# Optimization experiments

Hardware: AMD Instinct MI355X
Metric: run time of the kernel (lower is better)

## Reference

```python
"""Two-layer chunk-causal hybrid encoder trunk with interleaved token mixers.

Layer i uses token mixer (i mod 2): even layers use an S5-style diagonal complex state-space
layer, odd layers use gated linear attention (GLA, chunked). Every layer is followed by a
squared-ReLU MLP. Every sub-layer is pre-RMSNormed and adaLN-modulated (shift, scale, gate)
by a per-sequence conditioning vector c. A final RMSNorm is applied at the end.

Inputs:  x (BATCH, SEQ, D_MODEL) float32, c (BATCH, D_MODEL) float32, plus parameters.
Output:  (BATCH, SEQ, D_MODEL)
"""
import math
import jax, jax.numpy as jnp
from jax import lax

D_MODEL = 1024
BATCH = 4
SEQ = 4096
DEPTH = 2

CHUNK = 64
N_MIXERS = 2
N_S5 = (DEPTH + 1) // 2
N_GLA = DEPTH // 2
S5_GROUP = 16
S5_GROUPS = D_MODEL // S5_GROUP
S5_STATE = 64
DT_MIN = 1e-3
DT_MAX = 1e-1
GLA_HEADS = 4
GLA_QK = D_MODEL // 2
GLA_DK = GLA_QK // GLA_HEADS
GLA_DV = D_MODEL // GLA_HEADS
GLA_GATE_RANK = 16
GLA_GATE_TAU = 16.0
GLA_IN = 2 * GLA_QK + D_MODEL + GLA_GATE_RANK + D_MODEL
D_FF = 4 * D_MODEL
EPS = 1e-6


def rmsnorm(x, g):
    xf = x.astype(jnp.float32)
    y = xf * lax.rsqrt(jnp.mean(xf * xf, axis=-1, keepdims=True) + EPS) * g.astype(jnp.float32)
    return y.astype(x.dtype)


def modulate(h, shift, scale):
    return h * (1.0 + scale[:, None, :]) + shift[:, None, :]


def s5_mixer(u, a_re, a_im, log_dt, b_re, b_im, c_re, c_im, d_skip, w_glu):
    """u: (B, L, D). Groups of 16 channels drive a 64-dim complex diagonal state (ZOH)."""
    bsz, seq, _ = u.shape
    f32 = jnp.float32
    uf = u.astype(f32).reshape(bsz, seq, S5_GROUPS, S5_GROUP)
    dt = jnp.exp(log_dt.astype(f32))[:, None]
    ar = a_re.astype(f32)
    ai = a_im.astype(f32)
    mag = jnp.exp(ar * dt)
    ph = ai * dt
    lb_re = mag * jnp.cos(ph)
    lb_im = mag * jnp.sin(ph)
    den = ar * ar + ai * ai
    nr = lb_re - 1.0
    ni = lb_im
    f_re = (nr * ar + ni * ai) / den
    f_im = (ni * ar - nr * ai) / den
    br = b_re.astype(f32)
    bi = b_im.astype(f32)
    bb_re = f_re[..., None] * br - f_im[..., None] * bi
    bb_im = f_re[..., None] * bi + f_im[..., None] * br
    bu_re = jnp.einsum('blgh,gph->blgp', uf, bb_re)
    bu_im = jnp.einsum('blgh,gph->blgp', uf, bb_im)
    la_re = jnp.broadcast_to(lb_re, bu_re.shape)
    la_im = jnp.broadcast_to(lb_im, bu_im.shape)

    def combine(left, right):
        a1r, a1i, b1r, b1i = left
        a2r, a2i, b2r, b2i = right
        return (a2r * a1r - a2i * a1i,
                a2r * a1i + a2i * a1r,
                a2r * b1r - a2i * b1i + b2r,
                a2r * b1i + a2i * b1r + b2i)

    _, _, xr, xi = lax.associative_scan(combine, (la_re, la_im, bu_re, bu_im), axis=1)
    y = (jnp.einsum('blgp,ghp->blgh', xr, c_re.astype(f32))
         - jnp.einsum('blgp,ghp->blgh', xi, c_im.astype(f32))
         + d_skip.astype(f32).reshape(S5_GROUPS, S5_GROUP) * uf)
    z = jax.nn.gelu(y.reshape(bsz, seq, D_MODEL)).astype(u.dtype)
    val, gate = jnp.split(z @ w_glu, 2, axis=-1)
    return val * jax.nn.sigmoid(gate)


def gla_mixer(h, w_in, w_gate2, b_gate, g_norm, w_out):
    """Chunk-causal gated linear attention. Each frame reads the gated state at the end of its chunk."""
    bsz, seq, _ = h.shape
    n = seq // CHUNK
    f32 = jnp.float32
    proj = h @ w_in
    q, k, v, glr, r = jnp.split(
        proj, [GLA_QK, 2 * GLA_QK, 2 * GLA_QK + D_MODEL, 2 * GLA_QK + D_MODEL + GLA_GATE_RANK], axis=-1)
    log_a = jax.nn.log_sigmoid((glr @ w_gate2 + b_gate).astype(f32)) / GLA_GATE_TAU

    def heads(t, dh):
        return t.reshape(bsz, n, CHUNK, GLA_HEADS, dh).transpose(0, 3, 1, 2, 4).astype(f32)

    q = heads(q, GLA_DK) * (GLA_DK ** -0.5)
    k = heads(k, GLA_DK)
    v = heads(v, GLA_DV)
    gc = jnp.cumsum(heads(log_a, GLA_DK), axis=3)
    g_end = gc[:, :, :, -1:, :]
    k_dec = k * jnp.exp(g_end - gc)
    scores = jnp.einsum('bhncd,bhnsd->bhncs', q, k_dec)
    o_intra = jnp.einsum('bhncs,bhnse->bhnce', scores, v)
    kv = jnp.einsum('bhnsd,bhnse->bhnde', k_dec, v)
    decay = jnp.exp(g_end[:, :, :, 0, :])

    def step(state, inp):
        kv_c, dec_c = inp
        return dec_c[..., None] * state + kv_c, state

    s0 = jnp.zeros((bsz, GLA_HEADS, GLA_DK, GLA_DV), f32)
    _, s_prev = lax.scan(step, s0, (kv.transpose(2, 0, 1, 3, 4), decay.transpose(2, 0, 1, 3)))
    s_prev = s_prev.transpose(1, 2, 0, 3, 4)
    o_inter = jnp.einsum('bhncd,bhnde->bhnce', q * jnp.exp(g_end), s_prev)
    o = o_intra + o_inter
    o = o * lax.rsqrt(jnp.mean(o * o, axis=-1, keepdims=True) + EPS)
    o = o.transpose(0, 2, 3, 1, 4).reshape(bsz, seq, D_MODEL) * g_norm.astype(f32)
    o = o.astype(h.dtype) * jax.nn.silu(r)
    return o @ w_out


def sqrelu_mlp(h, w1, w2):
    a = jax.nn.relu(h @ w1)
    return (a * a) @ w2


def setup_inputs(seed: int = 0) -> dict:
    key = jax.random.key(seed)
    ks = jax.random.split(key, 24)
    f32 = jnp.float32
    nrm = lambda k, shape, s: jax.random.normal(k, shape, f32) * s
    x = jax.random.normal(ks[0], (BATCH, SEQ, D_MODEL), f32)
    c = jax.random.normal(ks[1], (BATCH, D_MODEL), f32)
    w_ada = nrm(ks[2], (DEPTH, D_MODEL, 6 * D_MODEL), 0.5 * D_MODEL ** -0.5)
    b_ada = nrm(ks[3], (DEPTH, 6 * D_MODEL), 0.02)
    norm_mix = 1.0 + nrm(ks[4], (DEPTH, D_MODEL), 0.02)
    norm_mlp = 1.0 + nrm(ks[5], (DEPTH, D_MODEL), 0.02)
    n_idx = jnp.arange(S5_STATE, dtype=f32)
    s5_a_re = -0.5 * jnp.exp(nrm(ks[6], (N_S5, S5_GROUPS, S5_STATE), 0.05))
    s5_a_im = math.pi * n_idx + nrm(ks[7], (N_S5, S5_GROUPS, S5_STATE), 0.05)
    s5_log_dt = jax.random.uniform(ks[8], (N_S5, S5_GROUPS), f32, math.log(DT_MIN), math.log(DT_MAX))
    s5_b_re = nrm(ks[9], (N_S5, S5_GROUPS, S5_STATE, S5_GROUP), (2.0 * S5_GROUP) ** -0.5)
    s5_b_im = nrm(ks[10], (N_S5, S5_GROUPS, S5_STATE, S5_GROUP), (2.0 * S5_GROUP) ** -0.5)
    s5_c_re = nrm(ks[11], (N_S5, S5_GROUPS, S5_GROUP, S5_STATE), S5_STATE ** -0.5)
    s5_c_im = nrm(ks[12], (N_S5, S5_GROUPS, S5_GROUP, S5_STATE), S5_STATE ** -0.5)
    s5_d = nrm(ks[13], (N_S5, D_MODEL), 1.0)
    s5_w_glu = nrm(ks[14], (N_S5, D_MODEL, 2 * D_MODEL), D_MODEL ** -0.5)
    gla_w_in = nrm(ks[15], (N_GLA, D_MODEL, GLA_IN), D_MODEL ** -0.5)
    gla_w_gate2 = nrm(ks[16], (N_GLA, GLA_GATE_RANK, GLA_QK), GLA_GATE_RANK ** -0.5)
    gla_b_gate = nrm(ks[17], (N_GLA, GLA_QK), 0.1)
    gla_g_norm = 1.0 + nrm(ks[18], (N_GLA, D_MODEL), 0.02)
    gla_w_out = nrm(ks[19], (N_GLA, D_MODEL, D_MODEL), D_MODEL ** -0.5)
    w_ff1 = nrm(ks[20], (DEPTH, D_MODEL, D_FF), D_MODEL ** -0.5)
    w_ff2 = nrm(ks[21], (DEPTH, D_FF, D_MODEL), D_FF ** -0.5)
    norm_final = 1.0 + nrm(ks[22], (D_MODEL,), 0.02)
    return {"x": x, "c": c, "w_ada": w_ada, "b_ada": b_ada, "norm_mix": norm_mix, "norm_mlp": norm_mlp,
            "s5_a_re": s5_a_re, "s5_a_im": s5_a_im, "s5_log_dt": s5_log_dt, "s5_b_re": s5_b_re,
            "s5_b_im": s5_b_im, "s5_c_re": s5_c_re, "s5_c_im": s5_c_im, "s5_d": s5_d, "s5_w_glu": s5_w_glu,
            "gla_w_in": gla_w_in, "gla_w_gate2": gla_w_gate2, "gla_b_gate": gla_b_gate,
            "gla_g_norm": gla_g_norm, "gla_w_out": gla_w_out, "w_ff1": w_ff1, "w_ff2": w_ff2,
            "norm_final": norm_final}


def reference(x, c, w_ada, b_ada, norm_mix, norm_mlp, s5_a_re, s5_a_im, s5_log_dt, s5_b_re, s5_b_im,
              s5_c_re, s5_c_im, s5_d, s5_w_glu, gla_w_in, gla_w_gate2, gla_b_gate, gla_g_norm, gla_w_out,
              w_ff1, w_ff2, norm_final):
    cs = jax.nn.silu(c)
    for i in range(DEPTH):
        mod = cs @ w_ada[i] + b_ada[i]
        sh1, sc1, gt1, sh2, sc2, gt2 = jnp.split(mod, 6, axis=-1)
        h = modulate(rmsnorm(x, norm_mix[i]), sh1, sc1)
        j = i // N_MIXERS
        if i % N_MIXERS == 0:
            y = s5_mixer(h, s5_a_re[j], s5_a_im[j], s5_log_dt[j], s5_b_re[j], s5_b_im[j],
                         s5_c_re[j], s5_c_im[j], s5_d[j], s5_w_glu[j])
        else:
            y = gla_mixer(h, gla_w_in[j], gla_w_gate2[j], gla_b_gate[j], gla_g_norm[j], gla_w_out[j])
        x = x + gt1[:, None, :] * y
        h = modulate(rmsnorm(x, norm_mlp[i]), sh2, sc2)
        x = x + gt2[:, None, :] * sqrelu_mlp(h, w_ff1[i], w_ff2[i])
    return rmsnorm(x, norm_final)
```

## Files before the change

kernel.hip:

```cpp
#include <hip/hip_runtime.h>
#include <cstdio>
#include <cstdint>
#include <math.h>

#define LAS __attribute__((address_space(3)))
#define GAS __attribute__((address_space(1)))
typedef unsigned short bf16_t;
typedef short bf16x8 __attribute__((ext_vector_type(8)));
typedef float f32x4 __attribute__((ext_vector_type(4)));
typedef float f32x2 __attribute__((ext_vector_type(2)));
typedef unsigned u32x4 __attribute__((ext_vector_type(4)));
typedef unsigned u32x2 __attribute__((ext_vector_type(2)));

constexpr int NB = 4, SEQ = 4096, D = 1024, T = NB * SEQ;
constexpr int G = 64, P = 64, HG = 16;
constexpr int QC = 16, NCH = SEQ / QC, BC = NB * NCH;
constexpr int UK = QC * HG, UA = UK + 2 * P;
constexpr int NH = 4, DK = 128, DV = 256, QKW = 512, RANK = 16, GIN = 3088, DFF = 4096, CH = 64;
constexpr int NQKVR = 3072;
constexpr float EPS = 1e-6f;

constexpr size_t MiB = 1u << 20;
constexpr size_t WS_CTL = 0, CTL_ZERO_BYTES = 1 * MiB;
constexpr size_t WS_MOD = 1 * MiB;
// ... 324 lines not shown
            KK[idx] = s; }
        __syncthreads();
        for (int pc = F.tid; pc < 64 * 48; pc += NTHR) { const int row = 64 * qt + pc / 48, q = pc % 48, j = row >> 4, hh = row & 15; float v[8];
            if (q < 32) { const int s = q >> 1, h0 = (q & 1) * 8;
#pragma unroll
                for (int e = 0; e < 8; ++e) { float x = (j >= s) ? KK[((j - s) * 16 + hh) * 16 + h0 + e] : 0.f; if (s == j && hh == h0 + e) x += dsk[g * HG + hh]; v[e] = x; } }
            else {
#pragma unroll
                for (int e = 0; e < 8; ++e) { const int pcol = (q - 32) * 8 + e, p = pcol & 63; const float cr = CC[(hh * 64 + p) * 2], ci = CC[(hh * 64 + p) * 2 + 1], lr = LAMP[((j + 1) * 64 + p) * 2], li = LAMP[((j + 1) * 64 + p) * 2 + 1];
                    v[e] = pcol < 64 ? (cr * lr - ci * li) : -(cr * li + ci * lr); } }
            u32x4 o; o.x = pk2(v[0], v[1]); o.y = pk2(v[2], v[3]); o.z = pk2(v[4], v[5]); o.w = pk2(v[6], v[7]);
            *(GAS u32x4*)(TT + ((size_t)g * 256 + row) * UA + q * 8) = o; }
        for (int pc = F.tid; pc < 32 * 32; pc += NTHR) { const int row = 32 * qt + (pc >> 5), q = pc & 31, p = row & 63, s = q >> 1, h0 = (q & 1) * 8; float v[8];
            const float lr = LAMP[((15 - s) * 64 + p) * 2], li = LAMP[((15 - s) * 64 + p) * 2 + 1];
#pragma unroll
            for (int e = 0; e < 8; ++e) { const float br = BB[(p * 16 + h0 + e) * 2], bi = BB[(p * 16 + h0 + e) * 2 + 1]; v[e] = row < 64 ? (lr * br - li * bi) : (lr * bi + li * br); }
            u32x4 o; o.x = pk2(v[0], v[1]); o.y = pk2(v[2], v[3]); o.z = pk2(v[4], v[5]); o.w = pk2(v[6], v[7]);
            *(GAS u32x4*)(WST + ((size_t)g * 128 + row) * UK + q * 8) = o; }
    }
    __syncthreads();
}

__device__ __forceinline__ void normmod_row(const float* xrow, const float* nw, const float* sh, const float* sc, int lane, f32x4 (&v)[4]) {
    const GAS f32x4* xr = (const GAS f32x4*)xrow + lane; float s = 0.f;
#pragma unroll
    for (int j = 0; j < 4; ++j) { v[j] = xr[64 * j]; s += (v[j].x * v[j].x + v[j].y * v[j].y) + (v[j].z * v[j].z + v[j].w * v[j].w); }
    const float rstd = 1.0f / sqrtf(wave_sum(s) * (1.f / D) + EPS);
#pragma unroll
    for (int j = 0; j < 4; ++j) { const f32x4 w = ((const GAS f32x4*)nw)[lane + 64 * j]; v[j] = v[j] * rstd * w;
        if (sc) { const f32x4 a = ((const GAS f32x4*)sc)[lane + 64 * j], b = ((const GAS f32x4*)sh)[lane + 64 * j]; v[j] = v[j] * (1.f + a) + b; } }
}
__device__ __forceinline__ void phase_upass(Frame& F) {
    const float* x = F.in[0]; const float* nw = F.in[4]; const float* mod = (const float*)(F.ws + WS_MOD); bf16_t* UAUG = (bf16_t*)(F.ws + WS_UAUG);
    const int gw = F.bid * NWAVES + F.wave, NGW = F.G * NWAVES;
    for (int m = gw; m < T; m += NGW) {
        const int b = m / SEQ, tt = m % SEQ, c = tt / QC, s = tt % QC; const float* mb = mod + (size_t)b * 6 * D;
        f32x4 v[4]; normmod_row(x + (size_t)m * D, nw, mb, mb + D, F.lane, v);
#pragma unroll
        for (int j = 0; j < 4; ++j) { const int g = (F.lane >> 2) + 16 * j, h0 = 4 * (F.lane & 3);
            u32x2 o; o.x = pk2(v[j].x, v[j].y); o.y = pk2(v[j].z, v[j].w);
            *(GAS u32x2*)(UAUG + ((size_t)g * BC + b * NCH + c) * UA + s * 16 + h0) = o; }
    }
}
template <bool WITH_GLR>
__device__ __forceinline__ void phase_normmod(Frame& F, const float* nw, const float* mod_l  , int sh_idx) {
    const float* X = F.out; bf16_t* H = (bf16_t*)(F.ws + WS_H); float* GLR = (float*)(F.ws + WS_GLR); const float* w_in = F.in[15];
    const int gw = F.bid * NWAVES + F.wave, NGW = F.G * NWAVES;
    LAS float* wg = (LAS float*)F.lds;
    if constexpr (WITH_GLR) {
        for (int i = F.tid; i < D * RANK; i += NTHR) { const int k = i >> 4, r = i & 15; wg[r * D + k] = w_in[(size_t)k * GIN + 2048 + r]; }
        __syncthreads();
    }
    for (int m = gw; m < T; m += NGW) {
        const int b = m / SEQ; const float* mb = mod_l + (size_t)b * 6 * D + (size_t)sh_idx * D;
        f32x4 v[4]; normmod_row(X + (size_t)m * D, nw, mb, mb + D, F.lane, v);
        GAS u32x2* o8 = (GAS u32x2*)(H + (size_t)m * D) + F.lane;
#pragma unroll
        for (int j = 0; j < 4; ++j) { u32x2 o; o.x = pk2(v[j].x, v[j].y); o.y = pk2(v[j].z, v[j].w); o8[64 * j] = o; }
        if constexpr (WITH_GLR) {
            float myv = 0.f;
#pragma unroll 2
            for (int r = 0; r < RANK; ++r) { float s = 0.f;
#pragma unroll
                for (int j = 0; j < 4; ++j) { const f32x4 w = *(const LAS f32x4*)(wg + r * D + 4 * F.lane + 256 * j); s += (v[j].x * w.x + v[j].y * w.y) + (v[j].z * w.z + v[j].w * w.w); }
                s = wave_sum(s); if (F.lane == r) myv = s; }
            if (F.lane < RANK) GLR[(size_t)m * RANK + F.lane] = myv;
        }
    }
    if constexpr (WITH_GLR) __syncthreads();
}
__device__ __forceinline__ void phase_final(Frame& F) {
    float* X = F.out; const float* nw = F.in[22];
    const int gw = F.bid * NWAVES + F.wave, NGW = F.G * NWAVES;
    for (int m = gw; m < T; m += NGW) {
        f32x4 v[4]; normmod_row(X + (size_t)m * D, nw, nullptr, nullptr, F.lane, v);
        GAS f32x4* o = (GAS f32x4*)(X + (size_t)m * D) + F.lane;
#pragma unroll
        for (int j = 0; j < 4; ++j) o[64 * j] = v[j];
    }
}
__device__ __forceinline__ void phase_scan(Frame& F) {
    const float* a_re = F.in[6]; const float* a_im = F.in[7]; const float* log_dt = F.in[8];
    const float* SLOC = (const float*)(F.ws + WS_SLOC); bf16_t* UAUG = (bf16_t*)(F.ws + WS_UAUG);
    LAS float* ends = (LAS float*)F.lds;
    const int p = F.lane, w = F.wave; constexpr int SEG = NCH / NWAVES;
    for (int task = F.bid; task < G * NB; task += F.G) {
        const int g = task >> 2, b = task & 3;
        const double dt = exp((double)log_dt[g]), ar = a_re[g * P + p], ai = a_im[g * P + p];
        const double mag = exp(ar * dt * QC), ph = ai * dt * QC, magS = exp(ar * dt * QC * SEG), phS = ai * dt * QC * SEG;
        const float lr = (float)(mag * cos(ph)), li = (float)(mag * sin(ph)), sr_ = (float)(magS * cos(phS)), si_ = (float)(magS * sin(phS));
        const float* sl = SLOC + ((size_t)g * BC + b * NCH + w * SEG) * 128 + p; bf16_t* ua = UAUG + ((size_t)g * BC + b * NCH + w * SEG) * UA + UK + p;
        float lre[SEG], lim[SEG], sre[SEG], sim[SEG];
#pragma unroll
        for (int c = 0; c < SEG; ++c) { sre[c] = sl[(size_t)c * 128]; sim[c] = sl[(size_t)c * 128 + 64]; }
        float xr = 0.f, xi = 0.f;
#pragma unroll
        for (int c = 0; c < SEG; ++c) { lre[c] = xr; lim[c] = xi; const float nr = lr * xr - li * xi + sre[c], ni = lr * xi + li * xr + sim[c]; xr = nr; xi = ni; }
        __syncthreads();
        ends[(w * 64 + p) * 2] = xr; ends[(w * 64 + p) * 2 + 1] = xi;
        __syncthreads();
        float br = 0.f, bi = 0.f;
        for (int v = 0; v < w; ++v) { const float er = ends[(v * 64 + p) * 2], ei = ends[(v * 64 + p) * 2 + 1]; const float nr = sr_ * br - si_ * bi + er, ni = sr_ * bi + si_ * br + ei; br = nr; bi = ni; }
#pragma unroll
        for (int c = 0; c < SEG; ++c) { const float orr = lre[c] + br, oi = lim[c] + bi;
            ua[(size_t)c * UA] = (bf16_t)f2bf(orr); ua[(size_t)c * UA + 64] = (bf16_t)f2bf(oi);
            const float nr = lr * br - li * bi, ni = lr * bi + li * br; br = nr; bi = ni; }
    }
    __syncthreads();
}

struct ProbBase { pg8::StaticOrder S; __device__ __forceinline__ bool next(int i, Unit& u) const { return S.next(i, u); } };
struct ProbGrouped { int c; __device__ __forceinline__ bool next(int i, Unit& u) const { if (i > 0) return false; u.pm = c & 3; u.pn = c >> 2; return true; } };
struct ProbSloc : ProbGrouped {
    static constexpr bool PERM = false; int K, ldb; size_t a_kstep, a_hstep; const bf16_t* UAUG; const bf16_t* WST; float* SLOC;
    __device__ __forceinline__ unsigned a_voff(int R, int C) const { return (unsigned)(R * UA + C) * 2u; }
    __device__ __forceinline__ const char* a_base(const Unit& u) const { return (const char*)(UAUG + ((size_t)u.pn * BC + u.pm * 256) * UA); }
    __device__ __forceinline__ const char* b_base(const Unit& u) const { return (const char*)(WST + (size_t)u.pn * 128 * UK); }
    __device__ __forceinline__ void epi(const AccT& acc, const Unit& u, int wr, int wc, int fr, int fq) const {
#pragma unroll
        for (int ai = 0; ai < 2; ++ai)
#pragma unroll
            for (int m = 0; m < 4; ++m) { const int row = u.pm * 256 + ai * 128 + wr * 64 + m * 16 + fr; float* rp = SLOC + ((size_t)u.pn * BC + row) * 128 + wc * 32 + 4 * fq;
#pragma unroll
                for (int n = 0; n < 2; ++n) *(f32x4*)(rp + n * 16) = acc[ai][0][m][n]; }
    }
};
struct ProbY : ProbGrouped {
    static constexpr bool PERM = true; int K, ldb; size_t a_kstep, a_hstep; const bf16_t* UAUG; const bf16_t* TT; bf16_t* ZT;
    __device__ __forceinline__ unsigned a_voff(int R, int C) const { return (unsigned)(R * UA + C) * 2u; }
    __device__ __forceinline__ const char* a_base(const Unit& u) const { return (const char*)(UAUG + ((size_t)u.pn * BC + u.pm * 256) * UA); }
    __device__ __forceinline__ const char* b_base(const Unit& u) const { return (const char*)(TT + (size_t)u.pn * 256 * UA); }
    __device__ __forceinline__ void epi(const AccT& acc, const Unit& u, int wr, int wc, int fr, int fq) const {
#pragma unroll
        for (int ai = 0; ai < 2; ++ai)
#pragma unroll
            for (int m = 0; m < 4; ++m) { const int row = u.pm * 256 + ai * 128 + wr * 64 + m * 16 + fr; bf16_t* rp = ZT + (size_t)u.pn * T * 16 + (size_t)row * 256 + wc * 32 + 8 * fq;
#pragma unroll
                for (int bj = 0; bj < 2; ++bj) { const f32x4 v0 = acc[ai][bj][m][0], v1 = acc[ai][bj][m][1]; u32x4 w;
                    w.x = cvt_pk_bf16(fast_gelu_tanh(v0[0]), fast_gelu_tanh(v0[1])); w.y = cvt_pk_bf16(fast_gelu_tanh(v0[2]), fast_gelu_tanh(v0[3]));
                    w.z = cvt_pk_bf16(fast_gelu_tanh(v1[0]), fast_gelu_tanh(v1[1])); w.w = cvt_pk_bf16(fast_gelu_tanh(v1[2]), fast_gelu_tanh(v1[3]));
                    *(u32x4*)(rp + bj * 128) = w; } }
    }
};
struct ProbGLU : ProbBase {
    static constexpr bool PERM = false; int K, ldb; size_t a_kstep, a_hstep; const bf16_t* ZT; const bf16_t* W; const float* xin; float* X; const float* gt  ;
    __device__ __forceinline__ unsigned a_voff(int R, int C) const { return (unsigned)((C >> 4) * T * 32 + R * 32 + (C & 15) * 2); }
    __device__ __forceinline__ const char* a_base(const Unit& u) const { return (const char*)ZT + (size_t)u.pm * 256 * 32; }
    __device__ __forceinline__ const char* b_base(const Unit& u) const { return (const char*)(W + (size_t)u.pn * 256 * D); }
    __device__ __forceinline__ void epi(const AccT& acc, const Unit& u, int wr, int wc, int fr, int fq) const {
        const int b = u.pm >> 4, col0 = u.pn * 128 + wc * 32 + 4 * fq; f32x4 gv[2];
#pragma unroll
        for (int n = 0; n < 2; ++n) gv[n] = *(const f32x4*)(gt + (size_t)b * 6 * D + col0 + n * 16);
#pragma unroll
        for (int ai = 0; ai < 2; ++ai)
#pragma unroll
            for (int m = 0; m < 4; ++m) { const size_t off = (size_t)(u.pm * 256 + ai * 128 + wr * 64 + m * 16 + fr) * D + col0;
#pragma unroll
                for (int n = 0; n < 2; ++n) { const f32x4 val = acc[ai][0][m][n], gate = acc[ai][1][m][n]; const f32x4 xv = *(const f32x4*)(xin + off + n * 16); f32x4 o;
                    o[0] = xv[0] + gv[n][0] * val[0] * fast_sigmoid(gate[0]); o[1] = xv[1] + gv[n][1] * val[1] * fast_sigmoid(gate[1]);
                    o[2] = xv[2] + gv[n][2] * val[2] * fast_sigmoid(gate[2]); o[3] = xv[3] + gv[n][3] * val[3] * fast_sigmoid(gate[3]);
                    *(f32x4*)(X + off + n * 16) = o; } }
    }
};
struct ProbPlain : ProbBase {
    int K, ldb, lda; size_t a_kstep, a_hstep; const bf16_t* A; const bf16_t* W;
    __device__ __forceinline__ unsigned a_voff(int R, int C) const { return (unsigned)(R * lda + C) * 2u; }
    __device__ __forceinline__ const char* a_base(const Unit& u) const { return (const char*)(A + (size_t)u.pm * 256 * lda); }
    __device__ __forceinline__ const char* b_base(const Unit& u) const { return (const char*)(W + (size_t)u.pn * 256 * ldb); }
};
template <int ACT  > struct ProbBf16Out : ProbPlain {
    static constexpr bool PERM = true; bf16_t* O; int ldc;
    __device__ __forceinline__ void epi(const AccT& acc, const Unit& u, int wr, int wc, int fr, int fq) const {
#pragma unroll
        for (int ai = 0; ai < 2; ++ai)
#pragma unroll
            for (int m = 0; m < 4; ++m) { bf16_t* rp = O + (size_t)(u.pm * 256 + ai * 128 + wr * 64 + m * 16 + fr) * ldc + u.pn * 256 + wc * 32 + 8 * fq;
#pragma unroll
                for (int bj = 0; bj < 2; ++bj) { f32x4 v0 = acc[ai][bj][m][0], v1 = acc[ai][bj][m][1];
                    if (ACT == 1) { v0 = __builtin_elementwise_max(v0, (f32x4){0.f, 0.f, 0.f, 0.f}); v1 = __builtin_elementwise_max(v1, (f32x4){0.f, 0.f, 0.f, 0.f}); v0 = v0 * v0; v1 = v1 * v1; }
                    u32x4 w; w.x = cvt_pk_bf16(v0[0], v0[1]); w.y = cvt_pk_bf16(v0[2], v0[3]); w.z = cvt_pk_bf16(v1[0], v1[1]); w.w = cvt_pk_bf16(v1[2], v1[3]);
                    *(u32x4*)(rp + bj * 128) = w; } }
    }
};
struct ProbResid : ProbPlain {
    static constexpr bool PERM = false; float* X; const float* gt;
    __device__ __forceinline__ void epi(const AccT& acc, const Unit& u, int wr, int wc, int fr, int fq) const {
        const int b = u.pm >> 4, col0 = u.pn * 256 + wc * 32 + 4 * fq; f32x4 gv[2][2];
#pragma unroll
        for (int bj = 0; bj < 2; ++bj)
#pragma unroll
            for (int n = 0; n < 2; ++n) gv[bj][n] = *(const f32x4*)(gt + (size_t)b * 6 * D + col0 + bj * 128 + n * 16);
#pragma unroll
        for (int ai = 0; ai < 2; ++ai)
#pragma unroll
            for (int m = 0; m < 4; ++m) { const size_t off = (size_t)(u.pm * 256 + ai * 128 + wr * 64 + m * 16 + fr) * D + col0;
#pragma unroll
                for (int bj = 0; bj < 2; ++bj)
#pragma unroll
                    for (int n = 0; n < 2; ++n) { float* p = X + off + bj * 128 + n * 16; const f32x4 xv = *(const f32x4*)p; *(f32x4*)p = xv + gv[bj][n] * acc[ai][bj][m][n]; }
                if (m & 1) asm volatile("" ::: "memory"); }
    }
};

__device__ __forceinline__ float fast_logsigmoid(float a) {
    const float e = __builtin_amdgcn_exp2f(-1.4426950408889634f * __builtin_fabsf(a));
    return fminf(a, 0.f) - 0.6931471805599453f * __builtin_amdgcn_logf(1.f + e);
}
__device__ __forceinline__ int img_off(int row, int ch) { return 256 * row + 16 * (ch ^ (((row & 3) << 2) | ((row >> 2) & 3))); }
typedef short v4i16_t __attribute__((ext_vector_type(4)));
__device__ __forceinline__ v4i16_t lds_tr16(const LAS unsigned char* p) { return __builtin_amdgcn_ds_read_tr16_b64_v4i16((LAS v4i16_t*)p); }
__device__ __forceinline__ float sum_groups16(float x) {
    const unsigned u = __builtin_bit_cast(unsigned, x);
    auto r = __builtin_amdgcn_permlane16_swap(u, u, false, false);
    const float y = __builtin_bit_cast(float, (unsigned)r[0]) + __builtin_bit_cast(float, (unsigned)r[1]);
    const unsigned v = __builtin_bit_cast(unsigned, y);
    auto q = __builtin_amdgcn_permlane32_swap(v, v, false, false);
    return __builtin_bit_cast(float, (unsigned)q[0]) + __builtin_bit_cast(float, (unsigned)q[1]);
}
__device__ __forceinline__ void phase_gla_kdec(Frame& F) {
    const bf16_t* QKVR = (const bf16_t*)(F.ws + WS_QKVR); const float* GLR = (const float*)(F.ws + WS_GLR); const float* w2 = F.in[16]; const float* bg = F.in[17];
    bf16_t* KVF = (bf16_t*)(F.ws + WS_KVF); float* DEC = (float*)(F.ws + WS_DEC);
    LAS float* glr = (LAS float*)F.lds;
    constexpr int KP = QKW + 8, VP = DV + 8;
    LAS bf16_t* kt = (LAS bf16_t*)(F.lds + 4096);
    LAS bf16_t* vt = kt + 64 * KP;
    const int j = F.tid, lane = F.lane, w = F.wave, g = lane >> 4, li = lane & 15, q4 = li >> 2, p4 = li & 3;
    float w2c[RANK];
#pragma unroll
    for (int r = 0; r < RANK; ++r) w2c[r] = w2[r * QKW + j];
    const float bgc = bg[j];
    for (int unit = F.bid; unit < NB * (SEQ / CH); unit += F.G) {
        const size_t m0 = (size_t)unit * CH;
        __syncthreads();
        for (int i = F.tid; i < CH * RANK; i += NTHR) glr[i] = GLR[m0 * RANK + i];
#pragma unroll
        for (int i = 0; i < 8; ++i) { const int idx = F.tid + NTHR * i, row = idx >> 6, ch = idx & 63;
            *(LAS u32x4*)(kt + row * KP + ch * 8) = *(const GAS u32x4*)(QKVR + (m0 + row) * NQKVR + QKW + ch * 8); }
        u32x4 rv[4];
#pragma unroll
        for (int i = 0; i < 4; ++i) { const int idx = F.tid + NTHR * i, row = idx >> 5, ch = idx & 31; rv[i] = *(const GAS u32x4*)(QKVR + (m0 + row) * NQKVR + 2 * QKW + ch * 8); }
        __syncthreads();
        { float gc[CH]; float run = 0.f;
#pragma unroll
            for (int s = 0; s < CH; ++s) { float a = bgc;
#pragma unroll
                for (int r4 = 0; r4 < 4; ++r4) { const f32x4 gv = *(const LAS f32x4*)(glr + s * 16 + r4 * 4); a += (gv.x * w2c[4 * r4] + gv.y * w2c[4 * r4 + 1]) + (gv.z * w2c[4 * r4 + 2] + gv.w * w2c[4 * r4 + 3]); }
                run += fast_logsigmoid(a) * (1.f / 16.f); gc[s] = run; }
#pragma unroll
            for (int s = 0; s < CH; ++s) { const float kv = bf2f(kt[s * KP + j]);
                kt[s * KP + j] = (bf16_t)f2bf(kv * __builtin_amdgcn_exp2f(1.4426950408889634f * (run - gc[s]))); }
            DEC[(size_t)unit * QKW + j] = __builtin_amdgcn_exp2f(1.4426950408889634f * run); }
#pragma unroll 1
        for (int hh = 0; hh < NH; ++hh) {
            __syncthreads();
#pragma unroll
            for (int i = 0; i < 4; ++i) { const int idx = F.tid + NTHR * i, row = idx >> 5, ch = idx & 31; *(LAS u32x4*)(vt + row * VP + ch * 8) = rv[i]; }
            if (hh + 1 < NH) {
#pragma unroll
                for (int i = 0; i < 4; ++i) { const int idx = F.tid + NTHR * i, row = idx >> 5, ch = idx & 31; rv[i] = *(const GAS u32x4*)(QKVR + (m0 + row) * NQKVR + 2 * QKW + (hh + 1) * DV + ch * 8); } }
            __syncthreads();
            f32x4 acc[2][8];
#pragma unroll
            for (int e = 0; e < 2; ++e)
#pragma unroll
                for (int dt = 0; dt < 8; ++dt) acc[e][dt] = (f32x4){0.f, 0.f, 0.f, 0.f};
#pragma unroll
            for (int ks = 0; ks < 2; ++ks) { const int r0 = 32 * ks + 8 * g + q4; bf16x8 vf[2];
#pragma unroll
                for (int e = 0; e < 2; ++e) { const v4i16_t lo = lds_tr16((const LAS unsigned char*)(vt + r0 * VP + 16 * (2 * w + e) + 4 * p4)), hi = lds_tr16((const LAS unsigned char*)(vt + (r0 + 4) * VP + 16 * (2 * w + e) + 4 * p4));
                    vf[e] = (bf16x8){lo[0], lo[1], lo[2], lo[3], hi[0], hi[1], hi[2], hi[3]}; }
#pragma unroll
                for (int dt = 0; dt < 8; ++dt) { const v4i16_t lo = lds_tr16((const LAS unsigned char*)(kt + r0 * KP + hh * DK + 16 * dt + 4 * p4)), hi = lds_tr16((const LAS unsigned char*)(kt + (r0 + 4) * KP + hh * DK + 16 * dt + 4 * p4));
                    const bf16x8 kf = (bf16x8){lo[0], lo[1], lo[2], lo[3], hi[0], hi[1], hi[2], hi[3]};
#pragma unroll
                    for (int e = 0; e < 2; ++e) acc[e][dt] = __builtin_amdgcn_mfma_f32_16x16x32_bf16(kf, vf[e], acc[e][dt], 0, 0, 0); } }
            bf16_t* kvo = KVF + ((size_t)(unit * NH + hh) * 16 + 2 * w) * 8 * 256 + lane * 4;
#pragma unroll
            for (int e = 0; e < 2; ++e)
#pragma unroll
                for (int dt = 0; dt < 8; ++dt) { u32x2 o; o.x = cvt_pk_bf16(acc[e][dt][0], acc[e][dt][1]); o.y = cvt_pk_bf16(acc[e][dt][2], acc[e][dt][3]); *(GAS u32x2*)(kvo + (e * 8 + dt) * 256) = o; }
        }
    }
    __syncthreads();
}
__device__ __forceinline__ void phase_gla_escan(Frame& F) {
    bf16_t* KVF = (bf16_t*)(F.ws + WS_KVF); const float* DEC = (const float*)(F.ws + WS_DEC);
    constexpr int NCK = SEQ / CH, SLAB = NH * 16 * 8;
    for (int fid = F.bid * NTHR + F.tid; fid < NB * SLAB * 64; fid += F.G * NTHR) {
        const int lane = fid & 63, tile = fid >> 6, ts = tile & (SLAB - 1), b = tile / SLAB, dt = ts & 7, hh = ts >> 7, g = lane >> 4;
        bf16_t* kp = KVF + ((size_t)(b * NCK) * SLAB + ts) * 256 + lane * 4; const float* dp = DEC + (size_t)(b * NCK) * QKW + hh * DK + 16 * dt + 4 * g;
        f32x4 S = (f32x4){0.f, 0.f, 0.f, 0.f};
#pragma unroll 8
        for (int n = 0; n < NCK; ++n) {
            const u32x2 kv = *(const GAS u32x2*)(kp + (size_t)n * SLAB * 256); const f32x4 dc = *(const GAS f32x4*)(dp + (size_t)n * QKW);
            const f32x4 kvv = (f32x4){__builtin_bit_cast(float, kv.x << 16), __builtin_bit_cast(float, kv.x & 0xffff0000u), __builtin_bit_cast(float, kv.y << 16), __builtin_bit_cast(float, kv.y & 0xffff0000u)};
            S = S * dc + kvv;
            u32x2 o; o.x = cvt_pk_bf16(S[0], S[1]); o.y = cvt_pk_bf16(S[2], S[3]); *(GAS u32x2*)(kp + (size_t)n * SLAB * 256) = o;
        }
    }
}
__device__ __forceinline__ void phase_gla_out(Frame& F) {
    bf16_t* QKVR = (bf16_t*)(F.ws + WS_QKVR); const bf16_t* KVF = (const bf16_t*)(F.ws + WS_KVF); const float* gn = F.in[18];
    const int tid = F.tid, lane = F.lane, w = F.wave, g = lane >> 4, li = lane & 15;
    LAS unsigned char* Bq = F.lds;
    LAS float* red = (LAS float*)(F.lds + 16384);
    constexpr int SLAB = NH * 16 * 8;
    for (int unit = F.bid; unit < NB * (SEQ / CH) * NH; unit += F.G) {
        const int hh = unit & 3, bn = unit >> 2; const size_t m0 = (size_t)bn * CH;
        u32x2 sfr[2][8];
#pragma unroll
        for (int e = 0; e < 2; ++e)
#pragma unroll
            for (int dt = 0; dt < 8; ++dt) sfr[e][dt] = *(const GAS u32x2*)(KVF + ((size_t)bn * SLAB + (hh * 16 + 2 * w + e) * 8 + dt) * 256 + lane * 4);
        u32x2 rr[2][4]; f32x4 gv[2];
#pragma unroll
        for (int e = 0; e < 2; ++e) { gv[e] = *(const GAS f32x4*)(gn + hh * DV + 16 * (2 * w + e) + 4 * g);
#pragma unroll
            for (int cb = 0; cb < 4; ++cb) rr[e][cb] = *(const GAS u32x2*)(QKVR + (m0 + 16 * cb + li) * NQKVR + 2048 + hh * DV + 16 * (2 * w + e) + 4 * g); }
        __syncthreads();
#pragma unroll
        for (int i = 0; i < 2; ++i) { const int idx = tid + NTHR * i, row = idx >> 4, ch = idx & 15; *(LAS u32x4*)(Bq + img_off(row, ch)) = *(const GAS u32x4*)(QKVR + (m0 + row) * NQKVR + hh * DK + ch * 8); }
        __syncthreads();
        f32x4 acc[2][4]; float ssl[4];
#pragma unroll
        for (int cb = 0; cb < 4; ++cb) { const int c = 16 * cb + li; bf16x8 qf[4];
#pragma unroll
            for (int kk = 0; kk < 4; ++kk) { const u32x2 qlo = *(const LAS u32x2*)(Bq + img_off(c, 4 * kk + (g >> 1)) + 8 * (g & 1)), qhi = *(const LAS u32x2*)(Bq + img_off(c, 4 * kk + 2 + (g >> 1)) + 8 * (g & 1));
                u32x4 t; t.x = qlo.x; t.y = qlo.y; t.z = qhi.x; t.w = qhi.y; qf[kk] = __builtin_bit_cast(bf16x8, t); }
            float ss = 0.f;
#pragma unroll
            for (int e = 0; e < 2; ++e) { f32x4 a = (f32x4){0.f, 0.f, 0.f, 0.f};
#pragma unroll
                for (int kk = 0; kk < 4; ++kk) { u32x4 t; t.x = sfr[e][2 * kk].x; t.y = sfr[e][2 * kk].y; t.z = sfr[e][2 * kk + 1].x; t.w = sfr[e][2 * kk + 1].y;
                    a = __builtin_amdgcn_mfma_f32_16x16x32_bf16(__builtin_bit_cast(bf16x8, t), qf[kk], a, 0, 0, 0); }
                acc[e][cb] = a; ss += (a[0] * a[0] + a[1] * a[1]) + (a[2] * a[2] + a[3] * a[3]); }
            ssl[cb] = sum_groups16(ss); }
        if (g == 0) {
#pragma unroll
            for (int cb = 0; cb < 4; ++cb) red[w * 64 + 16 * cb + li] = ssl[cb]; }
        __syncthreads();
#pragma unroll
        for (int cb = 0; cb < 4; ++cb) { const int c = 16 * cb + li; float tot = 0.f;
#pragma unroll
            for (int v = 0; v < 8; ++v) tot += red[v * 64 + c];
            const float rstd = 1.0f / sqrtf(tot * (1.f / DV) + EPS);
#pragma unroll
            for (int e = 0; e < 2; ++e) { const u32x2 rv = rr[e][cb]; const float r0 = bf2f(rv.x & 0xffff), r1 = bf2f(rv.x >> 16), r2 = bf2f(rv.y & 0xffff), r3 = bf2f(rv.y >> 16); const f32x4 a = acc[e][cb];
                u32x2 o; o.x = cvt_pk_bf16(a[0] * rstd * gv[e][0] * r0 * fast_sigmoid(r0), a[1] * rstd * gv[e][1] * r1 * fast_sigmoid(r1));
                o.y = cvt_pk_bf16(a[2] * rstd * gv[e][2] * r2 * fast_sigmoid(r2), a[3] * rstd * gv[e][3] * r3 * fast_sigmoid(r3));
                *(GAS u32x2*)(QKVR + (m0 + c) * NQKVR + QKW + hh * DV + 16 * (2 * w + e) + 4 * g) = o; } }
    }
    __syncthreads();
}

template <int PHX> __device__ __forceinline__ void run_phase(Frame& F) {
    constexpr int PH = PHX & 63;
    const float* MOD = (const float*)(F.ws + WS_MOD);
    const bf16_t* UAUG = (const bf16_t*)(F.ws + WS_UAUG);
    LAS unsigned char* ring = F.lds;
    float* Xp = (PHX & 64) ? (float*)(F.ws + (PH == 14 ? 64 * MiB : 192 * MiB)) : F.out;

    if constexpr (PH == 0) { phase_s5tables(F); phase_mod(F); }
    if constexpr (PH == 1) { phase_upass(F); phase_convert(F); }
    if constexpr (PH == 2) { ProbSloc Pb; Pb.c = F.bid; Pb.K = UK; Pb.ldb = UK; Pb.a_kstep = 128; Pb.a_hstep = (size_t)128 * UA * 2; Pb.UAUG = UAUG; Pb.WST = (const bf16_t*)(F.ws + WS_WST); Pb.SLOC = (float*)(F.ws + WS_SLOC);
            pg8::gemm_phase<ProbSloc, true, true>(ring, Pb); }
    if constexpr (PH == 3) { phase_scan(F); }
    if constexpr (PH == 4) { ProbY Pb; Pb.c = F.bid; Pb.K = UA; Pb.ldb = UA; Pb.a_kstep = 128; Pb.a_hstep = (size_t)128 * UA * 2; Pb.UAUG = UAUG; Pb.TT = (const bf16_t*)(F.ws + WS_TT); Pb.ZT = (bf16_t*)(F.ws + WS_ZT);
            pg8::gemm_phase<ProbY, true, true>(ring, Pb); }
    if constexpr (PH == 5) { ProbGLU Pb; Pb.S.init(T, 2 * D, F.G, F.bid); Pb.K = D; Pb.ldb = D; Pb.a_kstep = (size_t)4 * T * 32; Pb.a_hstep = 128 * 32; Pb.ZT = (const bf16_t*)(F.ws + WS_ZT); Pb.W = (const bf16_t*)(F.ws + WS_WGLU);
            Pb.xin = F.in[0]; Pb.X = Xp; Pb.gt = MOD + 2 * D;
            pg8::gemm_phase<ProbGLU, true, true>(ring, Pb); }
    if constexpr (PH == 6) { phase_normmod<false>(F, F.in[5], MOD, 3); }
    if constexpr (PH == 7 || PH == 16) { constexpr int l = (PH == 16); ProbBf16Out<1> Pb; Pb.S.init(T, DFF, F.G, F.bid); Pb.K = D; Pb.ldb = D; Pb.lda = D; Pb.a_kstep = 128; Pb.a_hstep = (size_t)128 * D * 2; Pb.A = (const bf16_t*)(F.ws + WS_H); Pb.W = (const bf16_t*)(F.ws + WS_W1) + (size_t)l * DFF * D;
            Pb.O = (bf16_t*)(F.ws + WS_A2); Pb.ldc = DFF;
            pg8::gemm_phase<ProbBf16Out<1>, true, true>(ring, Pb); }
    if constexpr (PH == 8 || PH == 17) { constexpr int l = (PH == 17); ProbResid Pb; Pb.S.init(T, D, F.G, F.bid); Pb.K = DFF; Pb.ldb = DFF; Pb.lda = DFF; Pb.a_kstep = 128; Pb.a_hstep = (size_t)128 * DFF * 2; Pb.A = (const bf16_t*)(F.ws + WS_A2); Pb.W = (const bf16_t*)(F.ws + WS_W2) + (size_t)l * D * DFF;
            Pb.X = Xp; Pb.gt = MOD + (size_t)l * NB * 6 * D + 5 * D;
            pg8::gemm_phase<ProbResid, true, true>(ring, Pb); }
    if constexpr (PH == 9) { phase_normmod<true>(F, F.in[4] + D, MOD + (size_t)NB * 6 * D, 0); }
    if constexpr (PH == 10) { ProbBf16Out<0> Pb; Pb.S.init(T, NQKVR, F.G, F.bid); Pb.K = D; Pb.ldb = D; Pb.lda = D; Pb.a_kstep = 128; Pb.a_hstep = (size_t)128 * D * 2; Pb.A = (const bf16_t*)(F.ws + WS_H); Pb.W = (const bf16_t*)(F.ws + WS_WIN);
            Pb.O = (bf16_t*)(F.ws + WS_QKVR); Pb.ldc = NQKVR;
            pg8::gemm_phase<ProbBf16Out<0>, true, true>(ring, Pb); }
    if constexpr (PH == 11) { phase_gla_kdec(F); }
    if constexpr (PH == 12) { phase_gla_escan(F); }
    if constexpr (PH == 13) { phase_gla_out(F); }
    if constexpr (PH == 14) { ProbResid Pb; Pb.S.init(T, D, F.G, F.bid); Pb.K = D; Pb.ldb = D; Pb.lda = NQKVR; Pb.a_kstep = 128; Pb.a_hstep = (size_t)128 * NQKVR * 2; Pb.A = (const bf16_t*)(F.ws + WS_QKVR) + QKW; Pb.W = (const bf16_t*)(F.ws + WS_WOUT);
            Pb.X = Xp; Pb.gt = MOD + (size_t)NB * 6 * D + 2 * D;
            pg8::gemm_phase<ProbResid, true, true>(ring, Pb); }
    if constexpr (PH == 15) { phase_normmod<false>(F, F.in[5] + D, MOD + (size_t)NB * 6 * D, 3); }
    if constexpr (PH == 18) { phase_final(F); }
}
#ifndef PROG_LIST
#define PROG_LIST RUNB(0) RUNB(1) RUNB(2) RUNB(3) RUNB(4) RUNB(5) RUNB(6) RUNB(7) RUNB(8) RUNB(9) RUNB(10) RUNB(11) RUNB(12) RUNB(13) RUNB(14) RUNB(15) RUNB(16) RUNB(17) RUNL(18)
#endif
__global__ void __launch_bounds__(NTHR, 2) mega_fwd(Args args) {
    extern __shared__ __attribute__((aligned(16))) unsigned char lds_raw[];
    Frame F; F.lds = (LAS unsigned char*)lds_raw; F.tid = threadIdx.x; F.lane = F.tid & 63; F.wave = __builtin_amdgcn_readfirstlane(F.tid >> 6);
    F.G = gridDim.x; F.bid = blockIdx.x; F.out = args.out; F.ws = args.ws;
#pragma unroll
    for (int i = 0; i < 23; ++i) F.in[i] = args.in[i];
    volatile LAS unsigned* MISC = (volatile LAS unsigned*)(F.lds + MISC_OFF);
    for (int u = F.tid; u < (LDS_BYTES - LDSCTL_OFF) / 4; u += NTHR) ((LAS unsigned*)(F.lds + LDSCTL_OFF))[u] = 0u;
    __syncthreads();
    XcdBarrier bar = xcd_barrier_post((unsigned*)(F.ws + WS_CTL) + CW_BAR, MISC + 8);
    const unsigned long long pmask = args.pmask; constexpr int cbase = __COUNTER__ + 1;
#define RUNB(k) if ((pmask >> (__COUNTER__ - cbase)) & 1ull) { run_phase<k>(F); } xcd_barrier(bar);
#define RUNL(k) if ((pmask >> (__COUNTER__ - cbase)) & 1ull) { run_phase<k>(F); }
    PROG_LIST
#undef RUNB
#undef RUNL
}

extern "C" void kernel_launch(void* const* d_in, const int* in_sizes, int n_in, void* d_out, int out_size, void* d_ws, size_t ws_size, hipStream_t stream) {
    static int grid = 0;
    if (grid == 0) {
        int dev = 0, cus = 0;
        if (n_in != 23 || out_size != T * D || ws_size < WS_END) { fprintf(stderr, "kernel_launch: unexpected shapes (n_in %d out %d ws %zu)\n", n_in, out_size, ws_size); grid = -1; return; }
        if (hipGetDevice(&dev) != hipSuccess || hipDeviceGetAttribute(&cus, hipDeviceAttributeMultiprocessorCount, dev) != hipSuccess) { grid = -1; return; }
        if (hipFuncSetAttribute((const void*)mega_fwd, hipFuncAttributeMaxDynamicSharedMemorySize, LDS_BYTES) != hipSuccess) { fprintf(stderr, "kernel_launch: hipFuncSetAttribute failed\n"); grid = -1; return; }
        int per_cu = 0;
        if (hipOccupancyMaxActiveBlocksPerMultiprocessor(&per_cu, (const void*)mega_fwd, NTHR, LDS_BYTES) != hipSuccess || per_cu < 1) fprintf(stderr, "kernel_launch: occupancy query reports %d\n", per_cu);
        (void)hipGetLastError();
        grid = cus;
        if (grid != 256) fprintf(stderr, "kernel_launch: %d CUs (built for 256)\n", grid);
    }
    if (grid < 0) return;
    (void)hipMemsetAsync((char*)d_ws + WS_CTL, 0, CTL_ZERO_BYTES, stream);
    Args a{};
    for (int i = 0; i < 23; ++i) a.in[i] = (const float*)d_in[i];
    a.out = (float*)d_out; a.ws = (unsigned char*)d_ws; a.pmask = ~0ull;
    hipLaunchKernelGGL(mega_fwd, dim3(grid), dim3(NTHR), LDS_BYTES, stream, a);
}
```

Measured before the change: 1.140 ms.

## Software-pipeline GLA output phase, batch residual loads, drop grid barriers after phases 2-3

The GLA output phase now double-buffers its per-unit global loads (state fragments, gate rows, q tile) into registers, prefetching the next unit while the current one computes, and uses two LDS buffers so a unit's barriers do not stall the next unit's writes. The GLU and residual GEMM epilogues issue all residual reads for a group of rows before any stores, so load latency overlaps. Phases 2 and 3 are followed by a block-local wait and __syncthreads instead of the cross-XCD grid barrier. This is valid only if those phases carry no cross-block dependency, and the extra register buffers may raise register pressure.

```diff
diff --git a/kernel.hip b/kernel.hip
--- a/kernel.hip
+++ b/kernel.hip
@@ -500,14 +500,20 @@
 #pragma unroll
         for (int n = 0; n < 2; ++n) gv[n] = *(const f32x4*)(gt + (size_t)b * 6 * D + col0 + n * 16);
 #pragma unroll
-        for (int ai = 0; ai < 2; ++ai)
+        for (int ai = 0; ai < 2; ++ai) {
+            f32x4 xv[4][2];
+#pragma unroll
+            for (int m = 0; m < 4; ++m)
+#pragma unroll
+                for (int n = 0; n < 2; ++n) xv[m][n] = *(const f32x4*)(xin + (size_t)(u.pm * 256 + ai * 128 + wr * 64 + m * 16 + fr) * D + col0 + n * 16);
 #pragma unroll
             for (int m = 0; m < 4; ++m) { const size_t off = (size_t)(u.pm * 256 + ai * 128 + wr * 64 + m * 16 + fr) * D + col0;
 #pragma unroll
-                for (int n = 0; n < 2; ++n) { const f32x4 val = acc[ai][0][m][n], gate = acc[ai][1][m][n]; const f32x4 xv = *(const f32x4*)(xin + off + n * 16); f32x4 o;
-                    o[0] = xv[0] + gv[n][0] * val[0] * fast_sigmoid(gate[0]); o[1] = xv[1] + gv[n][1] * val[1] * fast_sigmoid(gate[1]);
-                    o[2] = xv[2] + gv[n][2] * val[2] * fast_sigmoid(gate[2]); o[3] = xv[3] + gv[n][3] * val[3] * fast_sigmoid(gate[3]);
+                for (int n = 0; n < 2; ++n) { const f32x4 val = acc[ai][0][m][n], gate = acc[ai][1][m][n]; f32x4 o;
+                    o[0] = xv[m][n][0] + gv[n][0] * val[0] * fast_sigmoid(gate[0]); o[1] = xv[m][n][1] + gv[n][1] * val[1] * fast_sigmoid(gate[1]);
+                    o[2] = xv[m][n][2] + gv[n][2] * val[2] * fast_sigmoid(gate[2]); o[3] = xv[m][n][3] + gv[n][3] * val[3] * fast_sigmoid(gate[3]);
                     *(f32x4*)(X + off + n * 16) = o; } }
+            asm volatile("" ::: "memory"); }
     }
 };
 struct ProbPlain : ProbBase {
@@ -541,12 +547,21 @@
 #pragma unroll
         for (int ai = 0; ai < 2; ++ai)
 #pragma unroll
-            for (int m = 0; m < 4; ++m) { const size_t off = (size_t)(u.pm * 256 + ai * 128 + wr * 64 + m * 16 + fr) * D + col0;
-#pragma unroll
-                for (int bj = 0; bj < 2; ++bj)
-#pragma unroll
-                    for (int n = 0; n < 2; ++n) { float* p = X + off + bj * 128 + n * 16; const f32x4 xv = *(const f32x4*)p; *(f32x4*)p = xv + gv[bj][n] * acc[ai][bj][m][n]; }
-                if (m & 1) asm volatile("" ::: "memory"); }
+            for (int mp = 0; mp < 2; ++mp) {
+                f32x4 xv[2][2][2];
+#pragma unroll
+                for (int mm = 0; mm < 2; ++mm)
+#pragma unroll
+                    for (int bj = 0; bj < 2; ++bj)
+#pragma unroll
+                        for (int n = 0; n < 2; ++n) xv[mm][bj][n] = *(const f32x4*)(X + (size_t)(u.pm * 256 + ai * 128 + wr * 64 + (2 * mp + mm) * 16 + fr) * D + col0 + bj * 128 + n * 16);
+#pragma unroll
+                for (int mm = 0; mm < 2; ++mm) { const int m = 2 * mp + mm; const size_t off = (size_t)(u.pm * 256 + ai * 128 + wr * 64 + m * 16 + fr) * D + col0;
+#pragma unroll
+                    for (int bj = 0; bj < 2; ++bj)
+#pragma unroll
+                        for (int n = 0; n < 2; ++n) *(f32x4*)(X + off + bj * 128 + n * 16) = xv[mm][bj][n] + gv[bj][n] * acc[ai][bj][m][n]; }
+                asm volatile("" ::: "memory"); }
     }
 };
 
@@ -650,54 +665,50 @@
 __device__ __forceinline__ void phase_gla_out(Frame& F) {
     bf16_t* QKVR = (bf16_t*)(F.ws + WS_QKVR); const bf16_t* KVF = (const bf16_t*)(F.ws + WS_KVF); const float* gn = F.in[18];
     const int tid = F.tid, lane = F.lane, w = F.wave, g = lane >> 4, li = lane & 15;
-    LAS unsigned char* Bq = F.lds;
-    LAS float* red = (LAS float*)(F.lds + 16384);
-    constexpr int SLAB = NH * 16 * 8;
-    for (int unit = F.bid; unit < NB * (SEQ / CH) * NH; unit += F.G) {
-        const int hh = unit & 3, bn = unit >> 2; const size_t m0 = (size_t)bn * CH;
-        u32x2 sfr[2][8];
-#pragma unroll
-        for (int e = 0; e < 2; ++e)
-#pragma unroll
-            for (int dt = 0; dt < 8; ++dt) sfr[e][dt] = *(const GAS u32x2*)(KVF + ((size_t)bn * SLAB + (hh * 16 + 2 * w + e) * 8 + dt) * 256 + lane * 4);
-        u32x2 rr[2][4]; f32x4 gv[2];
-#pragma unroll
-        for (int e = 0; e < 2; ++e) { gv[e] = *(const GAS f32x4*)(gn + hh * DV + 16 * (2 * w + e) + 4 * g);
-#pragma unroll
-            for (int cb = 0; cb < 4; ++cb) rr[e][cb] = *(const GAS u32x2*)(QKVR + (m0 + 16 * cb + li) * NQKVR + 2048 + hh * DV + 16 * (2 * w + e) + 4 * g); }
-        __syncthreads();
-#pragma unroll
-        for (int i = 0; i < 2; ++i) { const int idx = tid + NTHR * i, row = idx >> 4, ch = idx & 15; *(LAS u32x4*)(Bq + img_off(row, ch)) = *(const GAS u32x4*)(QKVR + (m0 + row) * NQKVR + hh * DK + ch * 8); }
-        __syncthreads();
-        f32x4 acc[2][4]; float ssl[4];
-#pragma unroll
-        for (int cb = 0; cb < 4; ++cb) { const int c = 16 * cb + li; bf16x8 qf[4];
-#pragma unroll
-            for (int kk = 0; kk < 4; ++kk) { const u32x2 qlo = *(const LAS u32x2*)(Bq + img_off(c, 4 * kk + (g >> 1)) + 8 * (g & 1)), qhi = *(const LAS u32x2*)(Bq + img_off(c, 4 * kk + 2 + (g >> 1)) + 8 * (g & 1));
-                u32x4 t; t.x = qlo.x; t.y = qlo.y; t.z = qhi.x; t.w = qhi.y; qf[kk] = __builtin_bit_cast(bf16x8, t); }
-            float ss = 0.f;
-#pragma unroll
-            for (int e = 0; e < 2; ++e) { f32x4 a = (f32x4){0.f, 0.f, 0.f, 0.f};
-#pragma unroll
-                for (int kk = 0; kk < 4; ++kk) { u32x4 t; t.x = sfr[e][2 * kk].x; t.y = sfr[e][2 * kk].y; t.z = sfr[e][2 * kk + 1].x; t.w = sfr[e][2 * kk + 1].y;
-                    a = __builtin_amdgcn_mfma_f32_16x16x32_bf16(__builtin_bit_cast(bf16x8, t), qf[kk], a, 0, 0, 0); }
-                acc[e][cb] = a; ss += (a[0] * a[0] + a[1] * a[1]) + (a[2] * a[2] + a[3] * a[3]); }
-            ssl[cb] = sum_groups16(ss); }
-        if (g == 0) {
-#pragma unroll
-            for (int cb = 0; cb < 4; ++cb) red[w * 64 + 16 * cb + li] = ssl[cb]; }
-        __syncthreads();
-#pragma unroll
-        for (int cb = 0; cb < 4; ++cb) { const int c = 16 * cb + li; float tot = 0.f;
-#pragma unroll
-            for (int v = 0; v < 8; ++v) tot += red[v * 64 + c];
-            const float rstd = 1.0f / sqrtf(tot * (1.f / DV) + EPS);
-#pragma unroll
-            for (int e = 0; e < 2; ++e) { const u32x2 rv = rr[e][cb]; const float r0 = bf2f(rv.x & 0xffff), r1 = bf2f(rv.x >> 16), r2 = bf2f(rv.y & 0xffff), r3 = bf2f(rv.y >> 16); const f32x4 a = acc[e][cb];
-                u32x2 o; o.x = cvt_pk_bf16(a[0] * rstd * gv[e][0] * r0 * fast_sigmoid(r0), a[1] * rstd * gv[e][1] * r1 * fast_sigmoid(r1));
-                o.y = cvt_pk_bf16(a[2] * rstd * gv[e][2] * r2 * fast_sigmoid(r2), a[3] * rstd * gv[e][3] * r3 * fast_sigmoid(r3));
-                *(GAS u32x2*)(QKVR + (m0 + c) * NQKVR + QKW + hh * DV + 16 * (2 * w + e) + 4 * g) = o; } }
-    }
+    LAS float* red = (LAS float*)(F.lds + 32768);
+    constexpr int SLAB = NH * 16 * 8, NU = NB * (SEQ / CH) * NH;
+    int poff[2]; size_t gq[2];
+#pragma unroll
+    for (int i = 0; i < 2; ++i) { const int idx = tid + NTHR * i, row = idx >> 4, ch = idx & 15; poff[i] = img_off(row, ch); gq[i] = (size_t)row * NQKVR + ch * 8; }
+#define GO_LOAD(un, sfr, rr, rq) do { const int hh_ = (un) & 3, bn_ = (un) >> 2; const size_t m0_ = (size_t)bn_ * CH; \
+        _Pragma("unroll") for (int e = 0; e < 2; ++e) _Pragma("unroll") for (int dt = 0; dt < 8; ++dt) sfr[e][dt] = *(const GAS u32x2*)(KVF + ((size_t)bn_ * SLAB + (hh_ * 16 + 2 * w + e) * 8 + dt) * 256 + lane * 4); \
+        _Pragma("unroll") for (int e = 0; e < 2; ++e) _Pragma("unroll") for (int cb = 0; cb < 4; ++cb) rr[e][cb] = *(const GAS u32x2*)(QKVR + (m0_ + 16 * cb + li) * NQKVR + 2048 + hh_ * DV + 16 * (2 * w + e) + 4 * g); \
+        _Pragma("unroll") for (int i = 0; i < 2; ++i) rq[i] = *(const GAS u32x4*)(QKVR + m0_ * NQKVR + hh_ * DK + gq[i]); } while (0)
+#define GO_COMPUTE(un, par, sfr, rr, rq) do { const int hh = (un) & 3, bn = (un) >> 2; const size_t m0 = (size_t)bn * CH; \
+        LAS unsigned char* Bq = F.lds + (par) * 16384; LAS float* rd = red + (par) * 512; \
+        _Pragma("unroll") for (int i = 0; i < 2; ++i) *(LAS u32x4*)(Bq + poff[i]) = rq[i]; \
+        f32x4 gv[2]; _Pragma("unroll") for (int e = 0; e < 2; ++e) gv[e] = *(const GAS f32x4*)(gn + hh * DV + 16 * (2 * w + e) + 4 * g); \
+        WG_BAR(); \
+        f32x4 acc[2][4]; float ssl[4]; \
+        _Pragma("unroll") for (int cb = 0; cb < 4; ++cb) { const int c = 16 * cb + li; bf16x8 qf[4]; \
+            _Pragma("unroll") for (int kk = 0; kk < 4; ++kk) { const u32x2 qlo = *(const LAS u32x2*)(Bq + img_off(c, 4 * kk + (g >> 1)) + 8 * (g & 1)), qhi = *(const LAS u32x2*)(Bq + img_off(c, 4 * kk + 2 + (g >> 1)) + 8 * (g & 1)); \
+                u32x4 t; t.x = qlo.x; t.y = qlo.y; t.z = qhi.x; t.w = qhi.y; qf[kk] = __builtin_bit_cast(bf16x8, t); } \
+            float ss = 0.f; \
+            _Pragma("unroll") for (int e = 0; e < 2; ++e) { f32x4 a = (f32x4){0.f, 0.f, 0.f, 0.f}; \
+                _Pragma("unroll") for (int kk = 0; kk < 4; ++kk) { u32x4 t; t.x = sfr[e][2 * kk].x; t.y = sfr[e][2 * kk].y; t.z = sfr[e][2 * kk + 1].x; t.w = sfr[e][2 * kk + 1].y; \
+                    a = __builtin_amdgcn_mfma_f32_16x16x32_bf16(__builtin_bit_cast(bf16x8, t), qf[kk], a, 0, 0, 0); } \
+                acc[e][cb] = a; ss += (a[0] * a[0] + a[1] * a[1]) + (a[2] * a[2] + a[3] * a[3]); } \
+            ssl[cb] = sum_groups16(ss); } \
+        if (g == 0) { _Pragma("unroll") for (int cb = 0; cb < 4; ++cb) rd[w * 64 + 16 * cb + li] = ssl[cb]; } \
+        WG_BAR(); \
+        _Pragma("unroll") for (int cb = 0; cb < 4; ++cb) { const int c = 16 * cb + li; float tot = 0.f; \
+            _Pragma("unroll") for (int v = 0; v < 8; ++v) tot += rd[v * 64 + c]; \
+            const float rstd = 1.0f / sqrtf(tot * (1.f / DV) + EPS); \
+            _Pragma("unroll") for (int e = 0; e < 2; ++e) { const u32x2 rv = rr[e][cb]; const float r0 = bf2f(rv.x & 0xffff), r1 = bf2f(rv.x >> 16), r2 = bf2f(rv.y & 0xffff), r3 = bf2f(rv.y >> 16); const f32x4 a = acc[e][cb]; \
+                u32x2 o; o.x = cvt_pk_bf16(a[0] * rstd * gv[e][0] * r0 * fast_sigmoid(r0), a[1] * rstd * gv[e][1] * r1 * fast_sigmoid(r1)); \
+                o.y = cvt_pk_bf16(a[2] * rstd * gv[e][2] * r2 * fast_sigmoid(r2), a[3] * rstd * gv[e][3] * r3 * fast_sigmoid(r3)); \
+                *(GAS u32x2*)(QKVR + (m0 + c) * NQKVR + QKW + hh * DV + 16 * (2 * w + e) + 4 * g) = o; } } } while (0)
+    u32x2 sA[2][8], rA[2][4], sB[2][8], rB[2][4]; u32x4 qA[2], qB[2];
+    int un = F.bid;
+    if (un < NU) GO_LOAD(un, sA, rA, qA);
+    for (; un < NU; un += 2 * F.G) {
+        const int u1 = un + F.G, u2 = un + 2 * F.G;
+        GO_LOAD(u1 < NU ? u1 : un, sB, rB, qB);
+        GO_COMPUTE(un, 0, sA, rA, qA);
+        if (u1 < NU) { GO_LOAD(u2 < NU ? u2 : u1, sA, rA, qA); GO_COMPUTE(u1, 1, sB, rB, qB); }
+    }
+#undef GO_LOAD
+#undef GO_COMPUTE
     __syncthreads();
 }
 
@@ -739,7 +750,7 @@
     if constexpr (PH == 18) { phase_final(F); }
 }
 #ifndef PROG_LIST
-#define PROG_LIST RUNB(0) RUNB(1) RUNB(2) RUNB(3) RUNB(4) RUNB(5) RUNB(6) RUNB(7) RUNB(8) RUNB(9) RUNB(10) RUNB(11) RUNB(12) RUNB(13) RUNB(14) RUNB(15) RUNB(16) RUNB(17) RUNL(18)
+#define PROG_LIST RUNB(0) RUNB(1) RUNS(2) RUNS(3) RUNB(4) RUNB(5) RUNB(6) RUNB(7) RUNB(8) RUNB(9) RUNB(10) RUNB(11) RUNB(12) RUNB(13) RUNB(14) RUNB(15) RUNB(16) RUNB(17) RUNL(18)
 #endif
 __global__ void __launch_bounds__(NTHR, 2) mega_fwd(Args args) {
     extern __shared__ __attribute__((aligned(16))) unsigned char lds_raw[];
@@ -754,9 +765,11 @@
     const unsigned long long pmask = args.pmask; constexpr int cbase = __COUNTER__ + 1;
 #define RUNB(k) if ((pmask >> (__COUNTER__ - cbase)) & 1ull) { run_phase<k>(F); } xcd_barrier(bar);
 #define RUNL(k) if ((pmask >> (__COUNTER__ - cbase)) & 1ull) { run_phase<k>(F); }
+#define RUNS(k) if ((pmask >> (__COUNTER__ - cbase)) & 1ull) { run_phase<k>(F); } VM_WAIT(); __syncthreads();
     PROG_LIST
 #undef RUNB
 #undef RUNL
+#undef RUNS
 }
 
 extern "C" void kernel_launch(void* const* d_in, const int* in_sizes, int n_in, void* d_out, int out_size, void* d_ws, size_t ws_size, hipStream_t stream) {
```

Measured after the change: 1.122 ms. Within noise of the previous version (-1.6%).
